# Performance work log

Measured on AMD Instinct MI355X. Metric: run time of the kernel, lower is better.

## Reference

```python
"""One inference step (DEPTH layers) of a hybrid decoder with parallel head groups per layer.

Per layer:
  h = RMSNorm(x); z = h @ w_in (one combined projection, columns split among head groups)
  group A: sliding-window (128) grouped-query softmax attention with per-head learned sinks,
           per-head RMS QK-norm, no positional encoding, banded 128-query blocks
  group B: multi-scale retention (per-head decay gamma_h = 1 - 2^(-5-h)), rotary on q/k,
           chunkwise-recurrent form, per-head RMS norm, swish output gate
  x = x + concat(A, B) @ w_out
  x = x + relu(RMSNorm(x) @ w_up)^2 @ w_down

Inputs:
  x_prompt    (BATCH, SEQ, D_MODEL)          positions 0..SEQ-1
  x_sample    (DEC_BATCH, DEC_SEQ, D_MODEL)  positions PAST_LEN..PAST_LEN+DEC_SEQ-1
  cache_k_win (DEPTH, DEC_BATCH, W, ATT_KV_HEADS, ATT_HEAD_DIM)  last W=min(WINDOW,PAST_LEN) keys (post QK-norm)
  cache_v_win (DEPTH, DEC_BATCH, W, ATT_KV_HEADS, ATT_HEAD_DIM)  last W values
  state_ret   (DEPTH, DEC_BATCH, RET_HEADS, RET_DK, RET_DV)      retention state at position PAST_LEN-1
  weights (leading DEPTH axis).
Returns tuple:
  (y_prompt (BATCH, SEQ, D_MODEL),
   y_sample (DEC_BATCH, DEC_SEQ, D_MODEL),
   new_k_win_prompt (DEPTH, BATCH, W, ATT_KV_HEADS, ATT_HEAD_DIM),
   new_v_win_prompt (DEPTH, BATCH, W, ATT_KV_HEADS, ATT_HEAD_DIM),
   new_state_ret_prompt (DEPTH, BATCH, RET_HEADS, RET_DK, RET_DV),
   new_k_win_sample (DEPTH, DEC_BATCH, W, ATT_KV_HEADS, ATT_HEAD_DIM),
   new_v_win_sample (DEPTH, DEC_BATCH, W, ATT_KV_HEADS, ATT_HEAD_DIM),
   new_state_ret_sample (DEPTH, DEC_BATCH, RET_HEADS, RET_DK, RET_DV))
"""
import jax, jax.numpy as jnp
from jax import lax

D_MODEL = 2048
BATCH = 1
SEQ = 8192
DEPTH = 1
DEC_BATCH = 128
DEC_SEQ = 1
PAST_LEN = 8192

ATT_HEADS = 16
ATT_KV_HEADS = 2
ATT_HEAD_DIM = 64
ATT_GROUP = ATT_HEADS // ATT_KV_HEADS
WINDOW = 128
BLOCK = WINDOW
RET_HEADS = 4
RET_DK = 256
RET_DV = 256
RET_CHUNK = 128
ROPE_BASE = 10000.0
D_FF = 4 * D_MODEL
EPS = 1e-6

ATT_WIDTH = ATT_HEADS * ATT_HEAD_DIM
KV_WIDTH = ATT_KV_HEADS * ATT_HEAD_DIM
RET_QK_WIDTH = RET_HEADS * RET_DK
RET_V_WIDTH = RET_HEADS * RET_DV
MIX_WIDTH = ATT_WIDTH + RET_V_WIDTH
IN_WIDTH = ATT_WIDTH + 2 * KV_WIDTH + 2 * RET_QK_WIDTH + 2 * RET_V_WIDTH
IN_SPLITS = (ATT_WIDTH,
             ATT_WIDTH + KV_WIDTH,
             ATT_WIDTH + 2 * KV_WIDTH,
             ATT_WIDTH + 2 * KV_WIDTH + RET_QK_WIDTH,
             ATT_WIDTH + 2 * KV_WIDTH + 2 * RET_QK_WIDTH,
             ATT_WIDTH + 2 * KV_WIDTH + 2 * RET_QK_WIDTH + RET_V_WIDTH)


def _rmsnorm(x, g):
    xf = x.astype(jnp.float32)
    var = jnp.mean(jnp.square(xf), axis=-1, keepdims=True)
    return (xf * lax.rsqrt(var + EPS) * g.astype(jnp.float32)).astype(x.dtype)


def _rotary(x, pos):
    half = x.shape[-1] // 2
    inv = ROPE_BASE ** (-jnp.arange(half, dtype=jnp.float32) / half)
    ang = pos.astype(jnp.float32)[:, None] * inv[None, :]
    cos = jnp.cos(ang)[None, :, None, :]
    sin = jnp.sin(ang)[None, :, None, :]
    xf = x.astype(jnp.float32)
    x1, x2 = xf[..., :half], xf[..., half:]
    return jnp.concatenate([x1 * cos - x2 * sin, x2 * cos + x1 * sin], axis=-1).astype(x.dtype)


def _sink_softmax(s, mask, sinks):
    s = jnp.where(mask, s, -jnp.inf)
    sk = sinks.astype(jnp.float32).reshape(ATT_KV_HEADS, ATT_GROUP)[:, :, None, None]
    m = jnp.maximum(jnp.max(s, axis=-1, keepdims=True), sk)
    p = jnp.exp(s - m)
    return p / (jnp.sum(p, axis=-1, keepdims=True) + jnp.exp(sk - m))


def _swa_prompt(q, k, v, sinks):
    B, L = q.shape[:2]
    nb = L // BLOCK
    qb = q.reshape(B, nb, BLOCK, ATT_KV_HEADS, ATT_GROUP, ATT_HEAD_DIM)
    kb = k.reshape(B, nb, BLOCK, ATT_KV_HEADS, ATT_HEAD_DIM)
    vb = v.reshape(B, nb, BLOCK, ATT_KV_HEADS, ATT_HEAD_DIM)
    shift = ((0, 0), (1, 0), (0, 0), (0, 0), (0, 0))
    kk = jnp.concatenate([jnp.pad(kb[:, :-1], shift), kb], axis=2)
    vv = jnp.concatenate([jnp.pad(vb[:, :-1], shift), vb], axis=2)
    s = jnp.einsum('bnikgd,bnjkd->bnkgij', qb, kk,
                   preferred_element_type=jnp.float32) * (ATT_HEAD_DIM ** -0.5)
    blk = jnp.arange(nb)[:, None]
    qpos = blk * BLOCK + jnp.arange(BLOCK)[None, :]
    kpos = (blk - 1) * BLOCK + jnp.arange(2 * BLOCK)[None, :]
    rel = qpos[:, :, None] - kpos[:, None, :]
    mask = (rel >= 0) & (rel <= WINDOW) & (kpos[:, None, :] >= 0)
    p = _sink_softmax(s, mask[None, :, None, None], sinks)
    o = jnp.einsum('bnkgij,bnjkd->bnikgd', p.astype(v.dtype), vv)
    wb = min(WINDOW, L)
    return o.reshape(B, L, ATT_WIDTH), k[:, L - wb:], v[:, L - wb:]


def _swa_decode(q, k, v, k_buf, v_buf, sinks):
    B, T = q.shape[:2]
    W = k_buf.shape[1]
    kk = jnp.concatenate([k_buf, k], axis=1)
    vv = jnp.concatenate([v_buf, v], axis=1)
    qg = q.reshape(B, T, ATT_KV_HEADS, ATT_GROUP, ATT_HEAD_DIM)
    s = jnp.einsum('btkgd,bjkd->bkgtj', qg, kk,
                   preferred_element_type=jnp.float32) * (ATT_HEAD_DIM ** -0.5)
    qpos = PAST_LEN + jnp.arange(T)
    kpos = jnp.concatenate([PAST_LEN - W + jnp.arange(W), PAST_LEN + jnp.arange(T)])
    rel = qpos[:, None] - kpos[None, :]
    mask = (rel >= 0) & (rel <= WINDOW)
    p = _sink_softmax(s, mask[None, None, None], sinks)
    o = jnp.einsum('bkgtj,bjkd->btkgd', p.astype(v.dtype), vv)
    return o.reshape(B, T, ATT_WIDTH), kk[:, T:], vv[:, T:]


def _retention(q, k, v, s0):
    B, L = q.shape[:2]
    C = RET_CHUNK if L % RET_CHUNK == 0 else L
    n = L // C
    log_g = jnp.log1p(-jnp.exp2(-5.0 - jnp.arange(RET_HEADS, dtype=jnp.float32)))
    idx = jnp.arange(C, dtype=jnp.float32)
    rel = idx[:, None] - idx[None, :]
    dmask = jnp.where(rel[None] >= 0,
                      jnp.exp(log_g[:, None, None] * jnp.maximum(rel, 0.0)[None]), 0.0)
    qc = q.reshape(B, n, C, RET_HEADS, RET_DK)
    kc = k.reshape(B, n, C, RET_HEADS, RET_DK)
    vc = v.reshape(B, n, C, RET_HEADS, RET_DV)
    att = jnp.einsum('bnihd,bnjhd->bnhij', qc, kc) * dmask
    o_intra = jnp.einsum('bnhij,bnjhv->bnihv', att, vc)
    k_dec = kc * jnp.exp(log_g[None, :] * (C - 1.0 - idx)[:, None])[None, None, :, :, None]
    kv = jnp.einsum('bnjhd,bnjhv->bnhdv', k_dec, vc)
    chunk_decay = jnp.exp(log_g * C)[:, None, None]

    def step(s, kv_n):
        return chunk_decay * s + kv_n, s

    s_final, s_prev = lax.scan(step, s0, jnp.moveaxis(kv, 1, 0))
    s_prev = jnp.moveaxis(s_prev, 0, 1)
    q_dec = qc * jnp.exp(log_g[None, :] * (idx + 1.0)[:, None])[None, None, :, :, None]
    o_inter = jnp.einsum('bnihd,bnhdv->bnihv', q_dec, s_prev)
    return (o_intra + o_inter).reshape(B, L, RET_HEADS, RET_DV), s_final


def _layer(x, pos, k_buf, v_buf, s0, ln1_g, w_in, q_norm_g, k_norm_g, attn_sinks,
           ret_norm_g, w_out, ln2_g, w_up, w_down):
    B, L, _ = x.shape
    h = _rmsnorm(x, ln1_g)
    z = h @ w_in
    aq, ak, av, rq, rk, rv, rg = jnp.split(z, IN_SPLITS, axis=-1)
    aq = _rmsnorm(aq.reshape(B, L, ATT_HEADS, ATT_HEAD_DIM), q_norm_g)
    ak = _rmsnorm(ak.reshape(B, L, ATT_KV_HEADS, ATT_HEAD_DIM), k_norm_g)
    av = av.reshape(B, L, ATT_KV_HEADS, ATT_HEAD_DIM)
    if k_buf is None:
        a_out, k_new, v_new = _swa_prompt(aq, ak, av, attn_sinks)
    else:
        a_out, k_new, v_new = _swa_decode(aq, ak, av, k_buf, v_buf, attn_sinks)
    rq = _rotary(rq.reshape(B, L, RET_HEADS, RET_DK), pos)
    rk = _rotary(rk.reshape(B, L, RET_HEADS, RET_DK), pos)
    rv = rv.reshape(B, L, RET_HEADS, RET_DV)
    r_o, s_new = _retention(rq.astype(jnp.float32),
                            rk.astype(jnp.float32) * (RET_DK ** -0.5),
                            rv.astype(jnp.float32), s0.astype(jnp.float32))
    r_o = _rmsnorm(r_o, ret_norm_g.reshape(RET_HEADS, RET_DV)).reshape(B, L, RET_V_WIDTH)
    r_out = r_o.astype(x.dtype) * jax.nn.silu(rg)
    x = x + jnp.concatenate([a_out, r_out], axis=-1) @ w_out
    h2 = _rmsnorm(x, ln2_g)
    x = x + jnp.square(jax.nn.relu(h2 @ w_up)) @ w_down
    return x, k_new, v_new, s_new.astype(x.dtype)


def setup_inputs(seed: int = 0) -> dict:
    key = jax.random.key(seed)
    ks = jax.random.split(key, 16)
    wb = min(WINDOW, PAST_LEN)
    f32 = jnp.float32
    nrm = lambda k, shape, scale: jax.random.normal(k, shape, f32) * scale
    return {
        'x_prompt': nrm(ks[0], (BATCH, SEQ, D_MODEL), 1.0),
        'x_sample': nrm(ks[1], (DEC_BATCH, DEC_SEQ, D_MODEL), 1.0),
        'cache_k_win': nrm(ks[2], (DEPTH, DEC_BATCH, wb, ATT_KV_HEADS, ATT_HEAD_DIM), 1.0),
        'cache_v_win': nrm(ks[3], (DEPTH, DEC_BATCH, wb, ATT_KV_HEADS, ATT_HEAD_DIM), 1.0),
        'state_ret': nrm(ks[4], (DEPTH, DEC_BATCH, RET_HEADS, RET_DK, RET_DV), 0.3),
        'ln1_g': 1.0 + nrm(ks[5], (DEPTH, D_MODEL), 0.02),
        'w_in': nrm(ks[6], (DEPTH, D_MODEL, IN_WIDTH), D_MODEL ** -0.5),
        'q_norm_g': 1.0 + nrm(ks[7], (DEPTH, ATT_HEAD_DIM), 0.02),
        'k_norm_g': 1.0 + nrm(ks[8], (DEPTH, ATT_HEAD_DIM), 0.02),
        'attn_sinks': nrm(ks[9], (DEPTH, ATT_HEADS), 0.5),
        'ret_norm_g': 1.0 + nrm(ks[10], (DEPTH, RET_V_WIDTH), 0.02),
        'w_out': nrm(ks[11], (DEPTH, MIX_WIDTH, D_MODEL), MIX_WIDTH ** -0.5),
        'ln2_g': 1.0 + nrm(ks[12], (DEPTH, D_MODEL), 0.02),
        'w_up': nrm(ks[13], (DEPTH, D_MODEL, D_FF), D_MODEL ** -0.5),
        'w_down': nrm(ks[14], (DEPTH, D_FF, D_MODEL), D_FF ** -0.5),
    }


def reference(x_prompt, x_sample, cache_k_win, cache_v_win, state_ret, ln1_g, w_in, q_norm_g,
              k_norm_g, attn_sinks, ret_norm_g, w_out, ln2_g, w_up, w_down):
    pos_p = jnp.arange(x_prompt.shape[1], dtype=jnp.int32)
    pos_s = PAST_LEN + jnp.arange(x_sample.shape[1], dtype=jnp.int32)
    yp, ys = x_prompt, x_sample
    kp_l, vp_l, sp_l, ks_l, vs_l, ss_l = [], [], [], [], [], []
    s0_p = jnp.zeros((x_prompt.shape[0], RET_HEADS, RET_DK, RET_DV), jnp.float32)
    for l in range(DEPTH):
        w = (ln1_g[l], w_in[l], q_norm_g[l], k_norm_g[l], attn_sinks[l], ret_norm_g[l],
             w_out[l], ln2_g[l], w_up[l], w_down[l])
        yp, kp, vp, sp = _layer(yp, pos_p, None, None, s0_p, *w)
        ys, kn, vn, sn = _layer(ys, pos_s, cache_k_win[l], cache_v_win[l], state_ret[l], *w)
        kp_l.append(kp); vp_l.append(vp); sp_l.append(sp)
        ks_l.append(kn); vs_l.append(vn); ss_l.append(sn)
    return (yp, ys, jnp.stack(kp_l), jnp.stack(vp_l), jnp.stack(sp_l),
            jnp.stack(ks_l), jnp.stack(vs_l), jnp.stack(ss_l))
```

## Files before the change

### kernel.hip

```cpp
#include <hip/hip_runtime.h>
#include <hip/hip_cooperative_groups.h>
#include <cstdio>
#include <cstdint>
namespace cg = cooperative_groups;

#ifndef DUPMASK
#define DUPMASK 0
#endif
#define DI __device__ __forceinline__
#define LAS __attribute__((address_space(3)))
typedef float f32x2 __attribute__((ext_vector_type(2)));
typedef float f32x16 __attribute__((ext_vector_type(16)));
typedef short s16x4 __attribute__((ext_vector_type(4)));
typedef unsigned u32x2 __attribute__((ext_vector_type(2)));
typedef __bf16 bf16x2v __attribute__((ext_vector_type(2)));

constexpr int DM = 2048, LP = 8192, NS = 128, MR = LP + NS  , MP = 8448  ;
constexpr int INW = 5376, FF = 8192;
constexpr int C_AQ = 0, C_AK = 1024, C_AV = 1152, C_RQ = 1280, C_RK = 2304, C_RV = 3328, C_RG = 4352;
constexpr float EPS = 1e-6f;

DI unsigned pk2(float lo, float hi) { f32x2 v = {lo, hi}; return __builtin_bit_cast(unsigned, __builtin_convertvector(v, bf16x2v)); }
DI float bflo(unsigned u) { return __uint_as_float(u << 16); }
DI float bfhi(unsigned u) { return __uint_as_float(u & 0xffff0000u); }
// ... 349 lines not shown
        const bf16_t* p = src + (size_t)(2 * tp) * INW + dg * 8;
        const u32x4 a = *(const u32x4*)p, b = *(const u32x4*)(p + INW);
#pragma unroll
        for (int e = 0; e < 8; ++e) {
            const unsigned lo = (e & 1) ? (a[e >> 1] >> 16) : (a[e >> 1] & 0xffffu), hi = (e & 1) ? (b[e >> 1] & 0xffff0000u) : (b[e >> 1] << 16);
            *(LAS unsigned*)(img + (dg * 8 + e) * 264 + tp * 4) = lo | hi;
        }
    }
}

DI void ret_step1(LAS unsigned char* lds, const bf16_t* Z, float* KV, int n, int h, int tid) {
    LAS unsigned char* Kt = lds; LAS unsigned char* Vt = lds + 256 * 264;
    const int lane = tid & 63, wid = tid >> 6, r = lane & 31, hh = lane >> 5;
    stage_T128x256(Kt, Z + (size_t)(n * 128) * INW + C_RK + h * 256, tid);
    stage_T128x256(Vt, Z + (size_t)(n * 128) * INW + C_RV + h * 256, tid);
    __syncthreads();
    f32x16 acc[8];
#pragma unroll
    for (int i = 0; i < 8; ++i) acc[i] = zero16();
    const int dv0 = wid * 32;
#pragma unroll 2
    for (int s = 0; s < 8; ++s) {
        const LAS unsigned char* pa = Vt + (dv0 + r) * 264 + (16 * s + 8 * hh) * 2;
        const bf16x8 A = cat4(*(const LAS s16x4*)pa, *(const LAS s16x4*)(pa + 8));
#pragma unroll
        for (int dt = 0; dt < 8; ++dt) {
            const LAS unsigned char* pb = Kt + (dt * 32 + r) * 264 + (16 * s + 8 * hh) * 2;
            const bf16x8 B = cat4(*(const LAS s16x4*)pb, *(const LAS s16x4*)(pb + 8));
            acc[dt] = MFMA32(A, B, acc[dt]);
        }
    }
    float* out = KV + ((size_t)(n * 4 + h) * 256 + dv0) * 256;
#pragma unroll
    for (int dt = 0; dt < 8; ++dt)
#pragma unroll
        for (int i = 0; i < 16; ++i) out[(size_t)crow(i, hh) * 256 + dt * 32 + r] = acc[dt][i];
    __syncthreads();
}

DI void ret_scan(const float* KV, bf16_t* SP, float* o_state, int gt, int nthreads) {
    for (int e = gt; e < 65536; e += nthreads) {
        const int h = e >> 14, dv = (e >> 6) & 255, dk4 = (e & 63) * 4;
        const float lg = log1pf(-exp2f(-5.0f - (float)h)), Dc = __expf(128.0f * lg), c1 = __expf(127.0f * lg);
        const size_t base = ((size_t)(h * 256 + dv)) * 256 + dk4;
        f32x4 s = {0.f, 0.f, 0.f, 0.f};
        for (int n0 = 0; n0 < 64; n0 += 8) {
            f32x4 kv[8];
#pragma unroll
            for (int u = 0; u < 8; ++u) kv[u] = *(const f32x4*)(KV + (size_t)(n0 + u) * 262144 + base);
#pragma unroll
            for (int u = 0; u < 8; ++u) { u32x2 o; o.x = pk2(s[0], s[1]); o.y = pk2(s[2], s[3]); *(u32x2*)(SP + (size_t)(n0 + u) * 262144 + base) = o; s = s * Dc + kv[u] * c1; }
        }
#pragma unroll
        for (int j = 0; j < 4; ++j) o_state[((size_t)(h * 256 + dk4 + j)) * 256 + dv] = s[j];
    }
}

DI float silu_f(float x) { return x / (1.0f + __expf(-x)); }

DI void ret_step2(LAS unsigned char* lds, const bf16_t* Z, const bf16_t* SP, bf16_t* MIX, const float* rng, int n, int h, int tid) {
    LAS unsigned char* Kr = lds; LAS unsigned char* Vt = lds + 128 * 528; LAS float* red = (LAS float*)(lds + 128 * 528 + 256 * 264);
    const int lane = tid & 63, wid = tid >> 6, r = lane & 31, hh = lane >> 5;
    const bf16_t* zc = Z + (size_t)(n * 128) * INW;
#pragma unroll
    for (int k = 0; k < 8; ++k) { const int it = k * 512 + tid, row = it >> 5, c = it & 31;
        *(LAS u32x4*)(Kr + row * 528 + c * 16) = *(const u32x4*)(zc + (size_t)row * INW + C_RK + h * 256 + c * 8); }
    stage_T128x256(Vt, zc + C_RV + h * 256, tid);
    const int it_ = wid >> 1, dh = wid & 1;
    bf16x8 qf[16];
    { const bf16_t* qp = zc + (size_t)(32 * it_ + r) * INW + C_RQ + h * 256 + 8 * hh;
#pragma unroll
      for (int s = 0; s < 16; ++s) qf[s] = *(const bf16x8*)(qp + 16 * s); }
    f32x16 acc[4];
#pragma unroll
    for (int i = 0; i < 4; ++i) acc[i] = zero16();
    { const bf16_t* sp = SP + ((size_t)(n * 4 + h) * 256 + 128 * dh + r) * 256 + 8 * hh;
#pragma unroll
      for (int dt = 0; dt < 4; ++dt)
#pragma unroll
          for (int s = 0; s < 16; ++s) { const bf16x8 A = *(const bf16x8*)(sp + (size_t)dt * 32 * 256 + 16 * s); acc[dt] = MFMA32(A, qf[s], acc[dt]); } }
    const float gm = gamma_of(h);
#pragma unroll
    for (int dt = 0; dt < 4; ++dt) acc[dt] = acc[dt] * gm;
    __syncthreads();
    for (int jt = 0; jt <= it_; ++jt) {
        f32x16 X = zero16();
#pragma unroll
        for (int s = 0; s < 16; ++s) { const bf16x8 A = *(const LAS bf16x8*)(Kr + (32 * jt + r) * 528 + (16 * s + 8 * hh) * 2); X = MFMA32(A, qf[s], X); }
        if (jt == it_) {
#pragma unroll
            for (int i = 0; i < 16; ++i) X[i] = (crow(i, hh) > r) ? 0.f : X[i];
        }
#pragma unroll
        for (int s2 = 0; s2 < 2; ++s2) { const bf16x8 xs = pack8(X, s2);
#pragma unroll
            for (int dt = 0; dt < 4; ++dt) { const LAS unsigned char* pa = Vt + (128 * dh + 32 * dt + r) * 264 + (32 * jt + 16 * s2 + 4 * hh) * 2;
                const bf16x8 A = cat4(*(const LAS s16x4*)pa, *(const LAS s16x4*)(pa + 16)); acc[dt] = MFMA32(A, xs, acc[dt]); } }
    }
    float ss = 0.f;
#pragma unroll
    for (int dt = 0; dt < 4; ++dt)
#pragma unroll
        for (int i = 0; i < 16; ++i) ss += acc[dt][i] * acc[dt][i];
    ss += __shfl_xor(ss, 32);
    if (hh == 0) red[wid * 32 + r] = ss;
    __syncthreads();
    const float rstd = rsqrtf((red[wid * 32 + r] + red[(wid ^ 1) * 32 + r]) * (1.0f / 256.0f) + EPS);
    const size_t token = (size_t)n * 128 + 32 * it_ + r;
#pragma unroll
    for (int dt = 0; dt < 4; ++dt)
#pragma unroll
        for (int g4 = 0; g4 < 4; ++g4) {
            const int dv = 128 * dh + 32 * dt + 8 * g4 + 4 * hh;
            const u32x2 gz = *(const u32x2*)(Z + token * INW + C_RG + h * 256 + dv);
            const f32x4 gn = *(const f32x4*)(rng + h * 256 + dv);
            const float y0 = acc[dt][4 * g4 + 0] * rstd * gn[0] * silu_f(bflo(gz.x)), y1 = acc[dt][4 * g4 + 1] * rstd * gn[1] * silu_f(bfhi(gz.x));
            const float y2 = acc[dt][4 * g4 + 2] * rstd * gn[2] * silu_f(bflo(gz.y)), y3 = acc[dt][4 * g4 + 3] * rstd * gn[3] * silu_f(bfhi(gz.y));
            u32x2 o; o.x = pk2(y0, y1); o.y = pk2(y2, y3);
            *(u32x2*)(MIX + token * DM + 1024 + h * 256 + dv) = o;
        }
    __syncthreads();
}

DI void ret_decode_unit(LAS unsigned char* lds, const bf16_t* Z, const float* S0, float* S1, bf16_t* MIX, const float* rng, int b, int h, int tid) {
    LAS float* qv = (LAS float*)lds; LAS float* red = qv + 768;
    const int lane = tid & 63, wid = tid >> 6;
    const bf16_t* zrow = Z + (size_t)(LP + b) * INW;
    if (tid < 256) { qv[tid] = bf2f(zrow[C_RQ + h * 256 + tid]); qv[256 + tid] = bf2f(zrow[C_RK + h * 256 + tid]); qv[512 + tid] = bf2f(zrow[C_RV + h * 256 + tid]); }
    __syncthreads();
    const float gm = gamma_of(h);
    const f32x4 v4 = *(const LAS f32x4*)(qv + 512 + 4 * lane);
    f32x4 acc = {0.f, 0.f, 0.f, 0.f};
    const size_t off = ((size_t)(b * 4 + h) * 256 + wid * 32) * 256 + 4 * lane;
    const float* s0 = S0 + off; float* s1 = S1 + off;
#pragma unroll 1
    for (int rr = 0; rr < 32; rr += 8) {
        f32x4 s[8];
#pragma unroll
        for (int u = 0; u < 8; ++u) s[u] = __builtin_nontemporal_load((const f32x4*)(s0 + (size_t)(rr + u) * 256));
#pragma unroll
        for (int u = 0; u < 8; ++u) { const int dk = wid * 32 + rr + u; const float kk = qv[256 + dk], qq = qv[dk];
            const f32x4 sn = s[u] * gm + v4 * kk; __builtin_nontemporal_store(sn, (f32x4*)(s1 + (size_t)(rr + u) * 256)); acc += sn * qq; }
    }
    *(LAS f32x4*)(red + wid * 256 + 4 * lane) = acc;
    __syncthreads();
    if (wid == 0) {
        f32x4 o = {0.f, 0.f, 0.f, 0.f};
#pragma unroll
        for (int w = 0; w < 8; ++w) o += *(const LAS f32x4*)(red + w * 256 + 4 * lane);
        const float ssq = wave_sum((o[0] * o[0] + o[1] * o[1]) + (o[2] * o[2] + o[3] * o[3]));
        const float rstd = rsqrtf(ssq * (1.0f / 256.0f) + EPS);
        const u32x2 gz = *(const u32x2*)(zrow + C_RG + h * 256 + 4 * lane);
        const f32x4 gn = *(const f32x4*)(rng + h * 256 + 4 * lane);
        u32x2 y; y.x = pk2(o[0] * rstd * gn[0] * silu_f(bflo(gz.x)), o[1] * rstd * gn[1] * silu_f(bfhi(gz.x)));
        y.y = pk2(o[2] * rstd * gn[2] * silu_f(bflo(gz.y)), o[3] * rstd * gn[3] * silu_f(bfhi(gz.y)));
        *(u32x2*)(MIX + (size_t)(LP + b) * DM + 1024 + h * 256 + 4 * lane) = y;
    }
    __syncthreads();
}

DI void attn_prompt_unit(LAS unsigned char* lds, const bf16_t* Z, bf16_t* MIX, const float* gq, const float* gk, const float* sinks, float* o_k, float* o_v, int nb, int kh, int hf, int tid) {
    LAS unsigned char* Kn = lds; LAS unsigned char* Vt = lds + 256 * 144;
    const int lane = tid & 63, wid = tid >> 6, r = lane & 31, hh = lane >> 5;
    {
        const int row = tid >> 1, half = tid & 1; const int tok = (nb - 1) * 128 + row;
        u32x4 v[4];
#pragma unroll
        for (int c = 0; c < 4; ++c) v[c] = (u32x4){0u, 0u, 0u, 0u};
        if (tok >= 0) {
#pragma unroll
            for (int c = 0; c < 4; ++c) v[c] = *(const u32x4*)(Z + (size_t)tok * INW + C_AK + kh * 64 + half * 32 + c * 8);
        }
        float f[32]; float ss = 0.f;
#pragma unroll
        for (int c = 0; c < 4; ++c)
#pragma unroll
            for (int e = 0; e < 4; ++e) { f[c * 8 + 2 * e] = bflo(v[c][e]); f[c * 8 + 2 * e + 1] = bfhi(v[c][e]); }
#pragma unroll
        for (int e = 0; e < 32; ++e) ss += f[e] * f[e];
        ss += __shfl_xor(ss, 1);
        const float rstd = rsqrtf(ss * (1.0f / 64.0f) + EPS);
#pragma unroll
        for (int c = 0; c < 8; ++c) { const f32x4 g = *(const f32x4*)(gk + half * 32 + c * 4);
#pragma unroll
            for (int e = 0; e < 4; ++e) f[c * 4 + e] *= rstd * g[e]; }
#pragma unroll
        for (int c = 0; c < 4; ++c) { u32x4 w; w.x = pk2(f[c * 8], f[c * 8 + 1]); w.y = pk2(f[c * 8 + 2], f[c * 8 + 3]); w.z = pk2(f[c * 8 + 4], f[c * 8 + 5]); w.w = pk2(f[c * 8 + 6], f[c * 8 + 7]);
            *(LAS u32x4*)(Kn + row * 144 + half * 64 + c * 16) = w; }
        if (nb == 63 && hf == 0 && row >= 128) { float* o = o_k + ((size_t)(row - 128) * 2 + kh) * 64 + half * 32;
#pragma unroll
            for (int c = 0; c < 8; ++c) *(f32x4*)(o + c * 4) = (f32x4){f[c * 4], f[c * 4 + 1], f[c * 4 + 2], f[c * 4 + 3]}; }
    }
#pragma unroll
    for (int k = 0; k < 2; ++k) {
        const int it = k * 512 + tid, kpl = it & 15, dgl = (it >> 4) & 3, rest = it >> 6, dg = dgl + 4 * (rest & 1), kp = kpl + 16 * (rest >> 1);
        const int tok0 = (nb - 1) * 128 + 2 * kp;
        u32x4 a = {0u, 0u, 0u, 0u}, b = {0u, 0u, 0u, 0u};
        if (tok0 >= 0) { const bf16_t* p = Z + (size_t)tok0 * INW + C_AV + kh * 64 + dg * 8; a = *(const u32x4*)p; b = *(const u32x4*)(p + INW); }
#pragma unroll
        for (int e = 0; e < 8; ++e) {
            const unsigned lo = (e & 1) ? (a[e >> 1] >> 16) : (a[e >> 1] & 0xffffu), hi = (e & 1) ? (b[e >> 1] & 0xffff0000u) : (b[e >> 1] << 16);
            *(LAS unsigned*)(Vt + (dg * 8 + e) * 520 + kp * 4) = lo | hi;
        }
        if (nb == 63 && hf == 0 && kp >= 64) { float* o = o_v + ((size_t)(2 * kp - 128) * 2 + kh) * 64 + dg * 8;
#pragma unroll
            for (int e = 0; e < 4; ++e) { o[2 * e] = bflo(a[e]); o[2 * e + 1] = bfhi(a[e]); o[128 + 2 * e] = bflo(b[e]); o[128 + 2 * e + 1] = bfhi(b[e]); } }
    }
    __syncthreads();
    const int hq = kh * 8 + 4 * hf + (wid >> 1), qh = wid & 1;
    const float sink = sinks[hq];
#pragma unroll 1
    for (int qq = 0; qq < 2; ++qq) {
        const int qi = 2 * qh + qq; const size_t tokq = (size_t)nb * 128 + 32 * qi + r;
        bf16x8 qf[4];
        {   const bf16_t* qp = Z + tokq * INW + hq * 64 + 8 * hh;
            u32x4 raw[4]; float ss = 0.f;
#pragma unroll
            for (int s = 0; s < 4; ++s) { raw[s] = *(const u32x4*)(qp + 16 * s);
#pragma unroll
                for (int e = 0; e < 4; ++e) { const float lo = bflo(raw[s][e]), hi = bfhi(raw[s][e]); ss += lo * lo + hi * hi; } }
            ss += __shfl_xor(ss, 32);
            const float rstd = rsqrtf(ss * (1.0f / 64.0f) + EPS) * 0.125f;
#pragma unroll
            for (int s = 0; s < 4; ++s) { const f32x4 g0 = *(const f32x4*)(gq + 16 * s + 8 * hh), g1 = *(const f32x4*)(gq + 16 * s + 8 * hh + 4); u32x4 w;
                w.x = pk2(bflo(raw[s].x) * rstd * g0[0], bfhi(raw[s].x) * rstd * g0[1]); w.y = pk2(bflo(raw[s].y) * rstd * g0[2], bfhi(raw[s].y) * rstd * g0[3]);
                w.z = pk2(bflo(raw[s].z) * rstd * g1[0], bfhi(raw[s].z) * rstd * g1[1]); w.w = pk2(bflo(raw[s].w) * rstd * g1[2], bfhi(raw[s].w) * rstd * g1[3]);
                qf[s] = __builtin_bit_cast(bf16x8, w); }
        }
        f32x16 X[5];
#pragma unroll
        for (int t = 0; t < 5; ++t) { X[t] = zero16();
#pragma unroll
            for (int s = 0; s < 4; ++s) { const bf16x8 A = *(const LAS bf16x8*)(Kn + (32 * (qi + t) + r) * 144 + (16 * s + 8 * hh) * 2); X[t] = MFMA32(A, qf[s], X[t]); } }
        const int ii = 32 * qi + r;
        float m = -1e30f;
#pragma unroll
        for (int t = 0; t < 5; ++t)
#pragma unroll
            for (int i = 0; i < 16; ++i) { const int jj = 32 * (qi + t) + crow(i, hh); const bool ok = (jj >= ii) && (jj <= ii + 128) && (nb > 0 || jj >= 128);
                X[t][i] = ok ? X[t][i] : -1e30f; m = fmaxf(m, X[t][i]); }
        m = fmaxf(m, __shfl_xor(m, 32)); m = fmaxf(m, sink);
        float sum = 0.f;
#pragma unroll
        for (int t = 0; t < 5; ++t)
#pragma unroll
            for (int i = 0; i < 16; ++i) { const float p = __expf(X[t][i] - m); X[t][i] = p; sum += p; }
        sum += __shfl_xor(sum, 32);
        const float inv = 1.0f / (sum + __expf(sink - m));
        f32x16 o[2]; o[0] = zero16(); o[1] = zero16();
#pragma unroll
        for (int t = 0; t < 5; ++t)
#pragma unroll
            for (int s2 = 0; s2 < 2; ++s2) { const bf16x8 xs = pack8(X[t], s2);
#pragma unroll
                for (int dt = 0; dt < 2; ++dt) { const LAS unsigned char* pa = Vt + (32 * dt + r) * 520 + (32 * (qi + t) + 16 * s2 + 4 * hh) * 2;
                    const bf16x8 A = cat4(*(const LAS s16x4*)pa, *(const LAS s16x4*)(pa + 16)); o[dt] = MFMA32(A, xs, o[dt]); } }
#pragma unroll
        for (int dt = 0; dt < 2; ++dt)
#pragma unroll
            for (int g4 = 0; g4 < 4; ++g4) { u32x2 w; w.x = pk2(o[dt][4 * g4] * inv, o[dt][4 * g4 + 1] * inv); w.y = pk2(o[dt][4 * g4 + 2] * inv, o[dt][4 * g4 + 3] * inv);
                *(u32x2*)(MIX + tokq * DM + hq * 64 + 32 * dt + 8 * g4 + 4 * hh) = w; }
    }
    __syncthreads();
}

DI void attn_decode_unit(LAS unsigned char* lds, const bf16_t* Z, const float* ck, const float* cv, bf16_t* MIX, const float* gq, const float* gk, const float* sinks, float* o_k, float* o_v, int b, int kh, int tid) {
    LAS float* Kc = (LAS float*)lds; LAS float* Vc = Kc + 129 * 65; LAS float* qs = Vc + 129 * 64; LAS float* pw = qs + 512;
    const int lane = tid & 63, wid = tid >> 6;
#pragma unroll
    for (int k = 0; k < 4; ++k) {
        const int it = k * 512 + tid, w = it >> 4, c4 = (it & 15) * 4;
        const size_t src = ((size_t)(b * 128 + w) * 2 + kh) * 64 + c4;
        const f32x4 k4 = *(const f32x4*)(ck + src), v4 = *(const f32x4*)(cv + src);
#pragma unroll
        for (int e = 0; e < 4; ++e) { Kc[w * 65 + c4 + e] = k4[e]; Vc[w * 64 + c4 + e] = v4[e]; }
        if (w >= 1) { const size_t dst = ((size_t)(b * 128 + w - 1) * 2 + kh) * 64 + c4; *(f32x4*)(o_k + dst) = k4; *(f32x4*)(o_v + dst) = v4; }
    }
    const bf16_t* zrow = Z + (size_t)(LP + b) * INW;
    const size_t dnew = ((size_t)(b * 128 + 127) * 2 + kh) * 64 + lane;
    if (wid == 0) { const float kx = bf2f(zrow[C_AK + kh * 64 + lane]); const float ss = wave_sum(kx * kx); const float kn = kx * rsqrtf(ss * (1.0f / 64.0f) + EPS) * gk[lane];
        Kc[128 * 65 + lane] = kn; o_k[dnew] = kn; }
    if (wid == 1) { const float vx = bf2f(zrow[C_AV + kh * 64 + lane]); Vc[128 * 64 + lane] = vx; o_v[dnew] = vx; }
    const int hq = kh * 8 + wid;
    { const float qx = bf2f(zrow[hq * 64 + lane]); const float ss = wave_sum(qx * qx); qs[wid * 64 + lane] = qx * rsqrtf(ss * (1.0f / 64.0f) + EPS) * gq[lane] * 0.125f; }
    __syncthreads();
    float s1 = 0.f, s2 = 0.f;
#pragma unroll 8
    for (int d = 0; d < 64; ++d) { const float q = qs[wid * 64 + d]; s1 += q * Kc[lane * 65 + d]; s2 += q * Kc[(lane + 64) * 65 + d]; }
    const float s3 = wave_sum(qs[wid * 64 + lane] * Kc[128 * 65 + lane]);
    const float sink = sinks[hq];
    const float m = fmaxf(wave_max(fmaxf(s1, s2)), fmaxf(s3, sink));
    const float p1 = __expf(s1 - m), p2 = __expf(s2 - m), p3 = __expf(s3 - m);
    const float denom = wave_sum(p1 + p2) + p3 + __expf(sink - m);
    pw[wid * 132 + lane] = p1; pw[wid * 132 + 64 + lane] = p2; if (lane == 0) pw[wid * 132 + 128] = p3;
    __syncthreads();
    float o = 0.f;
#pragma unroll 3
    for (int j = 0; j < 129; ++j) o += pw[wid * 132 + j] * Vc[j * 64 + lane];
    MIX[(size_t)(LP + b) * DM + hq * 64 + lane] = (bf16_t)(pk2(o / denom, 0.f) & 0xffffu);
    __syncthreads();
}

template <class Epi>
DI void skinny_unit(LAS unsigned char* lds, const bf16_t* A, const bf16_t* Wt, int K, int unit, const Epi& E, int tid) {
    const int lane = tid & 63, wid = tid >> 6, r = lane & 31, hh = lane >> 5;
    const int c0 = (unit >> 1) * 32, r0 = (unit & 1) * 64;
    const int kw = K >> 3;
    const bf16_t* pa = A + (size_t)(r0 + r) * K + wid * kw + 8 * hh;
    const bf16_t* pb = Wt + (size_t)(c0 + r) * K + wid * kw + 8 * hh;
    const size_t a1o = (size_t)32 * K;
    f32x16 acc0 = zero16(), acc1 = zero16();
    bf16x8 b[4], a0[4], a1[4];
#pragma unroll
    for (int s = 0; s < 4; ++s) { b[s] = *(const bf16x8*)(pb + 16 * s); a0[s] = *(const bf16x8*)(pa + 16 * s); a1[s] = *(const bf16x8*)(pa + a1o + 16 * s); }
    for (int k = 64; k < kw; k += 64) {
        bf16x8 nb[4], na0[4], na1[4];
#pragma unroll
        for (int s = 0; s < 4; ++s) { nb[s] = *(const bf16x8*)(pb + k + 16 * s); na0[s] = *(const bf16x8*)(pa + k + 16 * s); na1[s] = *(const bf16x8*)(pa + a1o + k + 16 * s); }
#pragma unroll
        for (int s = 0; s < 4; ++s) { acc0 = MFMA32(a0[s], b[s], acc0); acc1 = MFMA32(a1[s], b[s], acc1); }
#pragma unroll
        for (int s = 0; s < 4; ++s) { b[s] = nb[s]; a0[s] = na0[s]; a1[s] = na1[s]; }
    }
#pragma unroll
    for (int s = 0; s < 4; ++s) { acc0 = MFMA32(a0[s], b[s], acc0); acc1 = MFMA32(a1[s], b[s], acc1); }
    LAS float* red = (LAS float*)lds;
#pragma unroll
    for (int i = 0; i < 16; ++i) { red[(wid * 64 + crow(i, hh)) * 32 + r] = acc0[i]; red[(wid * 64 + 32 + crow(i, hh)) * 32 + r] = acc1[i]; }
    __syncthreads();
    const int row = tid >> 3, c4 = (tid & 7) * 4;
    f32x4 s = {0.f, 0.f, 0.f, 0.f};
#pragma unroll
    for (int w = 0; w < 8; ++w) s += *(const LAS f32x4*)(red + (w * 64 + row) * 32 + c4);
    E(r0 + row, c0 + c4, s);
    __syncthreads();
}
struct SkOut { const float* xs; float* X1s; bf16_t* XGs; const float* g2;
    DI void operator()(int row, int col, f32x4 a) const { const f32x4 v = a + *(const f32x4*)(xs + (size_t)row * DM + col); *(f32x4*)(X1s + (size_t)row * DM + col) = v;
        const f32x4 g = *(const f32x4*)(g2 + col); u32x2 o; o.x = pk2(v[0] * g[0], v[1] * g[1]); o.y = pk2(v[2] * g[2], v[3] * g[3]); *(u32x2*)(XGs + (size_t)row * DM + col) = o; } };
struct SkUp { bf16_t* Us;
    DI void operator()(int row, int col, f32x4 a) const {
#pragma unroll
        for (int e = 0; e < 4; ++e) { a[e] = fmaxf(a[e], 0.f); a[e] *= a[e]; }
        u32x2 o; o.x = pk2(a[0], a[1]); o.y = pk2(a[2], a[3]); *(u32x2*)(Us + (size_t)row * FF + col) = o; } };
struct SkDown { float* Ys; const float* r2s;
    DI void operator()(int row, int col, f32x4 a) const { float* p = Ys + (size_t)row * DM + col; *(f32x4*)p = *(const f32x4*)p + a * r2s[row]; } };

#define RLX_AGENT __ATOMIC_RELAXED, __HIP_MEMORY_SCOPE_AGENT
#define XB_TMO      128
#define XB_XCNT(j)  (256  + 64 * (j))
#define XB_XSUB(j)  (1280 + 64 * (j))
#define XB_XGEN(j)  (2304 + 64 * (j))
#define XB_TOP      3328
#define XB_TOPGEN   3392
#define XCD_BAR_WORDS 3456
#define XB_SPIN_CAP (1u << 18)

__device__ __forceinline__ unsigned xb_ld(unsigned* p)              { return __hip_atomic_load(p, __ATOMIC_RELAXED, __HIP_MEMORY_SCOPE_AGENT); }
__device__ __forceinline__ unsigned xb_add(unsigned* p, unsigned v) { return __hip_atomic_fetch_add(p, v, __ATOMIC_RELAXED, __HIP_MEMORY_SCOPE_AGENT); }
__device__ __forceinline__ unsigned xb_xcc_id() { return (unsigned)__builtin_amdgcn_s_getreg((3 << 11) | 20) & 0xFu; }
#define XB_SPIN(cond, bar) do { unsigned _sp = 0; while (cond) { __builtin_amdgcn_s_sleep(1); \
    if ((++_sp & 255u) == 0u) { if (xb_ld(&(bar)[XB_TMO])) break; if (_sp > XB_SPIN_CAP) { atomicAdd(&(bar)[XB_TMO], 1u); break; } } } } while (0)

struct XcdBarrier {
    unsigned* bar; unsigned x;
    volatile LAS unsigned* st;
};

__device__ __forceinline__ XcdBarrier xcd_barrier_post(unsigned* bar, volatile LAS unsigned* st) {
    XcdBarrier b; b.bar = bar; b.x = xb_xcc_id(); b.st = st;
    if (threadIdx.x == 0) (void)xb_add(&bar[XB_XCNT(b.x)], 1u);
    return b;
}
__device__ __forceinline__ void xcd_barrier_complete(unsigned* bar, unsigned x, unsigned& nloc, unsigned& nx) {
    const unsigned G = gridDim.x * gridDim.y * gridDim.z;
    unsigned sum, cnt, mine, sp = 0u;
    for (;;) {
        sum = 0u; cnt = 0u; mine = 0u;
#pragma unroll
        for (unsigned j = 0; j < 16; ++j) { const unsigned c = xb_ld(&bar[XB_XCNT(j)]); sum += c; cnt += (c > 0u) ? 1u : 0u; mine = (j == x) ? c : mine; }
        if (sum == G) break;
        __builtin_amdgcn_s_sleep(1);
        if ((++sp & 255u) == 0u) { if (xb_ld(&bar[XB_TMO])) break; if (sp > XB_SPIN_CAP) { atomicAdd(&bar[XB_TMO], 1u); break; } }
    }
    nloc = mine > 0u ? mine : 1u; nx = cnt > 0u ? cnt : 1u;
}

__device__ __forceinline__ void xcd_barrier(const XcdBarrier& b) {
    asm volatile("s_waitcnt vmcnt(0)" ::: "memory");
    __syncthreads();
    if (threadIdx.x == 0) {
        unsigned* bar = b.bar;
        __builtin_amdgcn_s_waitcnt(0);
        unsigned nloc = b.st[0], nx = b.st[1];
        if (nloc == 0u) { xcd_barrier_complete(bar, b.x, nloc, nx); b.st[0] = nloc; b.st[1] = nx; }
        const unsigned old = xb_add(&bar[XB_XSUB(b.x)], 1u);
        const unsigned gen = old / nloc;
        if (old + 1u == (gen + 1u) * nloc) {
            __builtin_amdgcn_fence(__ATOMIC_RELEASE, "agent");
            asm volatile("s_waitcnt vmcnt(0)" ::: "memory");
            const unsigned og = xb_add(&bar[XB_TOP], 1u);
            const unsigned tg = og / nx;
            if (og + 1u == (tg + 1u) * nx) xb_add(&bar[XB_TOPGEN], 1u);
            else XB_SPIN(xb_ld(&bar[XB_TOPGEN]) == tg, bar);
            __builtin_amdgcn_fence(__ATOMIC_ACQUIRE, "agent");
            xb_add(&bar[XB_XGEN(b.x)], 1u);
            asm volatile("s_waitcnt vmcnt(0)" ::: "memory");
        } else {
            XB_SPIN(xb_ld(&bar[XB_XGEN(b.x)]) == gen, bar);
            __builtin_amdgcn_fence(__ATOMIC_ACQUIRE, "agent");
            asm volatile("s_waitcnt vmcnt(0)" ::: "memory");
        }
    }
    __syncthreads();
}

struct Args { const float* in[15]; float* out; unsigned char* ws; int ph_lo, ph_hi; };
constexpr int NPH = 8;

__global__ void __launch_bounds__(512, 2) fwd_kernel(Args a) {
    extern __shared__ __attribute__((aligned(16))) unsigned char lds_raw[];
    LAS unsigned char* lds = (LAS unsigned char*)lds_raw;
    cg::grid_group grid = cg::this_grid();
    const int tid = threadIdx.x, lane = tid & 63, wid = __builtin_amdgcn_readfirstlane(tid >> 6);
    const int G = gridDim.x, bx = blockIdx.x;
    unsigned char* ws = a.ws; float* out = a.out;
    const float* x_p = a.in[0]; const float* x_s = a.in[1]; const float* cache_k = a.in[2]; const float* cache_v = a.in[3]; const float* state0 = a.in[4];
    const float* ln1_g = a.in[5]; const float* w_in = a.in[6]; const float* gq = a.in[7]; const float* gk = a.in[8]; const float* sinks = a.in[9];
    const float* rng = a.in[10]; const float* w_out = a.in[11]; const float* ln2_g = a.in[12]; const float* w_up = a.in[13]; const float* w_dn = a.in[14];
    bf16_t* WIN = (bf16_t*)(ws + WS_WIN); bf16_t* WOUT = (bf16_t*)(ws + WS_WOUT); bf16_t* WUP = (bf16_t*)(ws + WS_WUP); bf16_t* WDN = (bf16_t*)(ws + WS_WDN);
    bf16_t* H1 = (bf16_t*)(ws + WS_H1); bf16_t* XG = H1; bf16_t* MIX = (bf16_t*)(ws + WS_MIX); bf16_t* Z = (bf16_t*)(ws + WS_Z); bf16_t* U = (bf16_t*)(ws + WS_U);
    float* PART = (float*)(ws + WS_PART); float* RSTD2 = (float*)(ws + WS_RSTD2); float* KV = (float*)(ws + WS_KV); bf16_t* SP = (bf16_t*)(ws + WS_SP);
    const int lo = a.ph_lo, hi = a.ph_hi;
#define IN(k) (lo <= (k) && (k) < hi)
    volatile LAS unsigned* MISC = (volatile LAS unsigned*)(lds + LDS_BYTES - 64);
    if (tid < 16) MISC[tid] = 0u;
    __syncthreads();
    const XcdBarrier bar = xcd_barrier_post((unsigned*)ws + 1024, MISC + 8);
    if (lo > hi) grid.sync();
#define SEAM(k) do { if (IN(k) && IN((k) + 1)) xcd_barrier(bar); } while (0)

    if (IN(0)) for (int rep_ = 0; rep_ < 1 + ((DUPMASK >> 0) & 1); ++rep_) { if (rep_) xcd_barrier(bar);
        LAS float* scr = (LAS float*)(lds + wid * 17408);
        const int gw = bx * 8 + wid, NGW = G * 8;
        constexpr int I_IN = (DM / 64) * (INW / 32);
        p0_convert(ResIn{w_in, WIN}, gw, NGW, I_IN, scr, lane);
        for (int m = gw; m < MP; m += NGW) {
            if (m < MR) rms_row(m < LP ? x_p + (size_t)m * DM : x_s + (size_t)(m - LP) * DM, ln1_g, H1 + (size_t)m * DM, lane);
            else {
#pragma unroll
                for (int j = 0; j < 8; ++j) *((u32x2*)(H1 + (size_t)m * DM) + lane + 64 * j) = (u32x2){0u, 0u};
            }
        }
    }
    SEAM(0);
    if (IN(1)) for (int rep_ = 0; rep_ < 1 + ((DUPMASK >> 1) & 1); ++rep_) { if (rep_) xcd_barrier(bar);
        pg8::Gemm g{H1, WIN, MP, INW, DM}; pg8::StaticOrder S; S.init(MP, INW, G, bx);
        pg8::EpiIn E{Z};
        pg8::gemm_phase<pg8::EpiIn, pg8::StaticOrder, true, true>(lds, g, S, E);
        {
            constexpr int NT = (MP / 256) * (INW / 256); const int rounds = (NT + G - 1) / G, first_idle = NT - (rounds - 1) * G;
            const int nidle = (first_idle < G) ? (G - first_idle) : G, me = (first_idle < G) ? (bx - first_idle) : bx;
            if (me >= 0) {
                LAS float* scr = (LAS float*)(lds + wid * 17408);
                constexpr int I_OUT = (DM / 64) * (DM / 32), I_UP = (DM / 64) * (FF / 32), I_DN = (FF / 64) * (DM / 32);
                p0_convert(ResRest{w_out, w_up, w_dn, WOUT, WUP, WDN}, me * 8 + wid, nidle * 8, I_OUT + I_UP + I_DN, scr, lane);
            }
        }
    }
    SEAM(1);
    if (IN(2)) for (int rep_ = 0; rep_ < 1 + ((DUPMASK >> 2) & 1); ++rep_) { if (rep_) xcd_barrier(bar);
        for (int u = bx; u < 256; u += G) ret_step1(lds, Z, KV, u >> 2, u & 3, tid);
        for (int u = bx; u < 256; u += G) attn_prompt_unit(lds, Z, MIX, gq, gk, sinks, out + O_KP, out + O_VP, u >> 2, (u >> 1) & 1, u & 1, tid);
        for (int u = bx; u < 256; u += G) attn_decode_unit(lds, Z, cache_k, cache_v, MIX, gq, gk, sinks, out + O_KS, out + O_VS, u >> 1, u & 1, tid);
    }
    SEAM(2);
    if (IN(3)) for (int rep_ = 0; rep_ < 1 + ((DUPMASK >> 3) & 1); ++rep_) { if (rep_) xcd_barrier(bar);
        ret_scan(KV, SP, out + O_SP, bx * 512 + tid, G * 512);
        if (G == 256) {
            if (bx < 128) ret_decode_unit(lds, Z, state0, out + O_SS, MIX, rng, bx >> 2, bx & 3, tid);
            else for (int j = 0; j < 3; ++j) { const int u = 128 + 3 * (bx - 128) + j; ret_decode_unit(lds, Z, state0, out + O_SS, MIX, rng, u >> 2, u & 3, tid); }
        } else for (int u = bx; u < 512; u += G) ret_decode_unit(lds, Z, state0, out + O_SS, MIX, rng, u >> 2, u & 3, tid);
    }
    SEAM(3);
    if (IN(4)) for (int rep_ = 0; rep_ < 1 + ((DUPMASK >> 4) & 1); ++rep_) { if (rep_) xcd_barrier(bar);
        for (int u = bx; u < 256; u += G) ret_step2(lds, Z, SP, MIX, rng, u >> 2, u & 3, tid);
    }
    SEAM(4);
    if (IN(5)) for (int rep_ = 0; rep_ < 1 + ((DUPMASK >> 5) & 1); ++rep_) { if (rep_) xcd_barrier(bar);
        pg8::Gemm g{MIX, WOUT, LP, DM, DM}; pg8::StaticOrder S; S.init(LP, DM, G, bx);
        pg8::EpiOut E{x_p, x_s, out + O_Y, XG, ln2_g, PART};
        pg8::gemm_phase<pg8::EpiOut, pg8::StaticOrder, true, true>(lds, g, S, E);
        const SkOut SE{x_s, out + O_Y + (size_t)LP * DM, XG + (size_t)LP * DM, ln2_g};
        for (int u = G - 1 - bx; u < 2 * (DM / 32); u += G) skinny_unit(lds, MIX + (size_t)LP * DM, WOUT, DM, u, SE, tid);
    }
    SEAM(5);
    if (IN(6)) for (int rep_ = 0; rep_ < 1 + ((DUPMASK >> 6) & 1); ++rep_) { if (rep_) xcd_barrier(bar);
        for (int row = bx + G * tid; row < LP; row += G * 512) { float s = 0.f;
#pragma unroll
            for (int j = 0; j < 8; ++j) { const f32x4 p = *(const f32x4*)(PART + (size_t)row * 32 + 4 * j); s += (p[0] + p[1]) + (p[2] + p[3]); }
            RSTD2[row] = 1.0f / (s * (1.0f / DM) + EPS); }
        for (int row = LP + bx * 8 + wid; row < MR; row += G * 8) {
            const float* xr = out + O_Y + (size_t)row * DM; float s = 0.f;
#pragma unroll
            for (int j = 0; j < 8; ++j) { const f32x4 v = *((const f32x4*)xr + lane + 64 * j); s += (v[0] * v[0] + v[1] * v[1]) + (v[2] * v[2] + v[3] * v[3]); }
            s = wave_sum(s); if (lane == 0) RSTD2[row] = 1.0f / (s * (1.0f / DM) + EPS); }
        pg8::Gemm g{XG, WUP, LP, FF, DM}; pg8::StaticOrder S; S.init(LP, FF, G, bx);
        pg8::EpiUp E{U};
        pg8::gemm_phase<pg8::EpiUp, pg8::StaticOrder, true, true>(lds, g, S, E);
        const SkUp SE{U + (size_t)LP * FF};
        for (int u = bx; u < 2 * (FF / 32); u += G) skinny_unit(lds, XG + (size_t)LP * DM, WUP, DM, u, SE, tid);
    }
    SEAM(6);
    if (IN(7)) {
        pg8::Gemm g{U, WDN, LP, DM, FF}; pg8::StaticOrder S; S.init(LP, DM, G, bx);
        pg8::EpiDown E{out + O_Y, RSTD2};
        pg8::gemm_phase<pg8::EpiDown, pg8::StaticOrder, true, true>(lds, g, S, E);
        const SkDown SE{out + O_Y + (size_t)LP * DM, RSTD2 + LP};
        for (int u = G - 1 - bx; u < 2 * (DM / 32); u += G) skinny_unit(lds, U + (size_t)LP * FF, WDN, FF, u, SE, tid);
    }
#undef IN
#undef SEAM
}

#ifndef N_LAUNCHES
#define N_LAUNCHES 1
#endif
extern "C" void kernel_launch(void* const* d_in, const int* in_sizes, int n_in, void* d_out, int out_size, void* d_ws, size_t ws_size, hipStream_t stream) {
    static int grid = 0;
    if (grid == 0) {
        if (n_in != 15 || (size_t)out_size != O_END || ws_size < WS_END) { fprintf(stderr, "kernel_launch: unexpected shapes (n_in %d out %d ws %zu)\n", n_in, out_size, ws_size); grid = -1; return; }
        int dev = 0, cus = 0, per_cu = 0;
        (void)hipGetDevice(&dev); (void)hipDeviceGetAttribute(&cus, hipDeviceAttributeMultiprocessorCount, dev);
        if (hipFuncSetAttribute((const void*)fwd_kernel, hipFuncAttributeMaxDynamicSharedMemorySize, LDS_BYTES) != hipSuccess) { fprintf(stderr, "kernel_launch: hipFuncSetAttribute failed\n"); grid = -1; return; }
        (void)hipOccupancyMaxActiveBlocksPerMultiprocessor(&per_cu, (const void*)fwd_kernel, 512, LDS_BYTES);
        (void)hipGetLastError();
        if (per_cu < 1) { fprintf(stderr, "kernel_launch: occupancy query says %d blocks per CU\n", per_cu); }
        grid = cus > 0 ? cus : 256;
    }
    if (grid < 0) return;
    if (hipMemsetAsync(d_ws, 0, 65536, stream) != hipSuccess) { fprintf(stderr, "kernel_launch: memset failed\n"); return; }
    Args a{};
    for (int i = 0; i < 15; ++i) a.in[i] = (const float*)d_in[i];
    a.out = (float*)d_out; a.ws = (unsigned char*)d_ws;
    if (N_LAUNCHES == 1) {
        a.ph_lo = 0; a.ph_hi = NPH;
        void* args[] = {&a};
        hipError_t e = hipLaunchCooperativeKernel((const void*)fwd_kernel, dim3(grid), dim3(512), args, LDS_BYTES, stream);
        if (e != hipSuccess) fprintf(stderr, "cooperative launch failed: %s (grid %d)\n", hipGetErrorString(e), grid);
    } else {
        for (int p = 0; p < NPH; ++p) { a.ph_lo = p; a.ph_hi = p + 1; hipLaunchKernelGGL(fwd_kernel, dim3(grid), dim3(512), LDS_BYTES, stream, a); }
    }
}
```

Measured before the change: 998.0 us.

## Restructure skinny decode GEMMs to cover all rows per unit and split-K the down projection

The skinny GEMM unit for the decode rows now covers all 128 rows per 32-column group (four MFMA tiles sharing each weight fragment) instead of splitting rows into two halves. Weight reads are no longer duplicated across row halves, and loads use a three-stage register pipeline over a fixed 2048-wide K slice. The down-projection decode GEMM is split four ways along K into fp32 slabs, and a new phase sums the slabs and applies the residual with the norm scale. This adds an extra grid barrier phase and slab traffic in exchange for more parallel units in the long-K GEMM.

```diff
diff --git a/kernel.hip b/kernel.hip
--- a/kernel.hip
+++ b/kernel.hip
@@ -675,37 +675,40 @@
 }
 
 template <class Epi>
-DI void skinny_unit(LAS unsigned char* lds, const bf16_t* A, const bf16_t* Wt, int K, int unit, const Epi& E, int tid) {
+DI void skinny_unit(LAS unsigned char* lds, const bf16_t* A, const bf16_t* Wt, int K, int cgi, int k0, const Epi& E, int tid) {
     const int lane = tid & 63, wid = tid >> 6, r = lane & 31, hh = lane >> 5;
-    const int c0 = (unit >> 1) * 32, r0 = (unit & 1) * 64;
-    const int kw = K >> 3;
-    const bf16_t* pa = A + (size_t)(r0 + r) * K + wid * kw + 8 * hh;
-    const bf16_t* pb = Wt + (size_t)(c0 + r) * K + wid * kw + 8 * hh;
-    const size_t a1o = (size_t)32 * K;
-    f32x16 acc0 = zero16(), acc1 = zero16();
-    bf16x8 b[4], a0[4], a1[4];
-#pragma unroll
-    for (int s = 0; s < 4; ++s) { b[s] = *(const bf16x8*)(pb + 16 * s); a0[s] = *(const bf16x8*)(pa + 16 * s); a1[s] = *(const bf16x8*)(pa + a1o + 16 * s); }
-    for (int k = 64; k < kw; k += 64) {
-        bf16x8 nb[4], na0[4], na1[4];
-#pragma unroll
-        for (int s = 0; s < 4; ++s) { nb[s] = *(const bf16x8*)(pb + k + 16 * s); na0[s] = *(const bf16x8*)(pa + k + 16 * s); na1[s] = *(const bf16x8*)(pa + a1o + k + 16 * s); }
-#pragma unroll
-        for (int s = 0; s < 4; ++s) { acc0 = MFMA32(a0[s], b[s], acc0); acc1 = MFMA32(a1[s], b[s], acc1); }
-#pragma unroll
-        for (int s = 0; s < 4; ++s) { b[s] = nb[s]; a0[s] = na0[s]; a1[s] = na1[s]; }
-    }
-#pragma unroll
-    for (int s = 0; s < 4; ++s) { acc0 = MFMA32(a0[s], b[s], acc0); acc1 = MFMA32(a1[s], b[s], acc1); }
+    const int c0 = cgi * 32;
+    const bf16_t* pa = A + (size_t)r * K + k0 + wid * 256 + 8 * hh;
+    const bf16_t* pb = Wt + (size_t)(c0 + r) * K + k0 + wid * 256 + 8 * hh;
+    const size_t rs = (size_t)32 * K;
+    f32x16 acc[4];
+#pragma unroll
+    for (int i = 0; i < 4; ++i) acc[i] = zero16();
+    bf16x8 fb[3][2], fa[3][2][4];
+#define SK_LOAD(buf, c) do { _Pragma("unroll") for (int s = 0; s < 2; ++s) { fb[buf][s] = *(const bf16x8*)(pb + 32 * (c) + 16 * s); \
+        _Pragma("unroll") for (int mt = 0; mt < 4; ++mt) fa[buf][s][mt] = *(const bf16x8*)(pa + mt * rs + 32 * (c) + 16 * s); } } while (0)
+#define SK_MMA(buf) do { _Pragma("unroll") for (int s = 0; s < 2; ++s) _Pragma("unroll") for (int mt = 0; mt < 4; ++mt) acc[mt] = MFMA32(fa[buf][s][mt], fb[buf][s], acc[mt]); } while (0)
+    SK_LOAD(0, 0); SK_LOAD(1, 1);
+    SK_LOAD(2, 2); SK_MMA(0);
+    SK_LOAD(0, 3); SK_MMA(1);
+    SK_LOAD(1, 4); SK_MMA(2);
+    SK_LOAD(2, 5); SK_MMA(0);
+    SK_LOAD(0, 6); SK_MMA(1);
+    SK_LOAD(1, 7); SK_MMA(2);
+    SK_MMA(0); SK_MMA(1);
+#undef SK_LOAD
+#undef SK_MMA
     LAS float* red = (LAS float*)lds;
 #pragma unroll
-    for (int i = 0; i < 16; ++i) { red[(wid * 64 + crow(i, hh)) * 32 + r] = acc0[i]; red[(wid * 64 + 32 + crow(i, hh)) * 32 + r] = acc1[i]; }
-    __syncthreads();
-    const int row = tid >> 3, c4 = (tid & 7) * 4;
-    f32x4 s = {0.f, 0.f, 0.f, 0.f};
-#pragma unroll
-    for (int w = 0; w < 8; ++w) s += *(const LAS f32x4*)(red + (w * 64 + row) * 32 + c4);
-    E(r0 + row, c0 + c4, s);
+    for (int mt = 0; mt < 4; ++mt)
+#pragma unroll
+        for (int i = 0; i < 16; ++i) red[(wid * 128 + mt * 32 + crow(i, hh)) * 32 + r] = acc[mt][i];
+    __syncthreads();
+    const int row = tid >> 2, c8 = (tid & 3) * 8;
+    f32x4 sa = {0.f, 0.f, 0.f, 0.f}, sb = {0.f, 0.f, 0.f, 0.f};
+#pragma unroll
+    for (int w = 0; w < 8; ++w) { sa += *(const LAS f32x4*)(red + (w * 128 + row) * 32 + c8); sb += *(const LAS f32x4*)(red + (w * 128 + row) * 32 + c8 + 4); }
+    E(row, c0 + c8, sa); E(row, c0 + c8 + 4, sb);
     __syncthreads();
 }
 struct SkOut { const float* xs; float* X1s; bf16_t* XGs; const float* g2;
@@ -716,8 +719,8 @@
 #pragma unroll
         for (int e = 0; e < 4; ++e) { a[e] = fmaxf(a[e], 0.f); a[e] *= a[e]; }
         u32x2 o; o.x = pk2(a[0], a[1]); o.y = pk2(a[2], a[3]); *(u32x2*)(Us + (size_t)row * FF + col) = o; } };
-struct SkDown { float* Ys; const float* r2s;
-    DI void operator()(int row, int col, f32x4 a) const { float* p = Ys + (size_t)row * DM + col; *(f32x4*)p = *(const f32x4*)p + a * r2s[row]; } };
+struct SkSlab { float* slab;
+    DI void operator()(int row, int col, f32x4 a) const { *(f32x4*)(slab + (size_t)row * DM + col) = a; } };
 
 #define RLX_AGENT __ATOMIC_RELAXED, __HIP_MEMORY_SCOPE_AGENT
 #define XB_TMO      128
@@ -789,7 +792,7 @@
 }
 
 struct Args { const float* in[15]; float* out; unsigned char* ws; int ph_lo, ph_hi; };
-constexpr int NPH = 8;
+constexpr int NPH = 9;
 
 __global__ void __launch_bounds__(512, 2) fwd_kernel(Args a) {
     extern __shared__ __attribute__((aligned(16))) unsigned char lds_raw[];
@@ -803,7 +806,7 @@
     const float* rng = a.in[10]; const float* w_out = a.in[11]; const float* ln2_g = a.in[12]; const float* w_up = a.in[13]; const float* w_dn = a.in[14];
     bf16_t* WIN = (bf16_t*)(ws + WS_WIN); bf16_t* WOUT = (bf16_t*)(ws + WS_WOUT); bf16_t* WUP = (bf16_t*)(ws + WS_WUP); bf16_t* WDN = (bf16_t*)(ws + WS_WDN);
     bf16_t* H1 = (bf16_t*)(ws + WS_H1); bf16_t* XG = H1; bf16_t* MIX = (bf16_t*)(ws + WS_MIX); bf16_t* Z = (bf16_t*)(ws + WS_Z); bf16_t* U = (bf16_t*)(ws + WS_U);
-    float* PART = (float*)(ws + WS_PART); float* RSTD2 = (float*)(ws + WS_RSTD2); float* KV = (float*)(ws + WS_KV); bf16_t* SP = (bf16_t*)(ws + WS_SP);
+    float* PART = (float*)(ws + WS_PART); float* RSTD2 = (float*)(ws + WS_RSTD2); float* KV = (float*)(ws + WS_KV); bf16_t* SP = (bf16_t*)(ws + WS_SP); float* SLAB = (float*)(ws + WS_SP);
     const int lo = a.ph_lo, hi = a.ph_hi;
 #define IN(k) (lo <= (k) && (k) < hi)
     volatile LAS unsigned* MISC = (volatile LAS unsigned*)(lds + LDS_BYTES - 64);
@@ -865,7 +868,7 @@
         pg8::EpiOut E{x_p, x_s, out + O_Y, XG, ln2_g, PART};
         pg8::gemm_phase<pg8::EpiOut, pg8::StaticOrder, true, true>(lds, g, S, E);
         const SkOut SE{x_s, out + O_Y + (size_t)LP * DM, XG + (size_t)LP * DM, ln2_g};
-        for (int u = G - 1 - bx; u < 2 * (DM / 32); u += G) skinny_unit(lds, MIX + (size_t)LP * DM, WOUT, DM, u, SE, tid);
+        for (int u = G - 1 - bx; u < DM / 32; u += G) skinny_unit(lds, MIX + (size_t)LP * DM, WOUT, DM, u, 0, SE, tid);
     }
     SEAM(5);
     if (IN(6)) for (int rep_ = 0; rep_ < 1 + ((DUPMASK >> 6) & 1); ++rep_) { if (rep_) xcd_barrier(bar);
@@ -882,15 +885,22 @@
         pg8::EpiUp E{U};
         pg8::gemm_phase<pg8::EpiUp, pg8::StaticOrder, true, true>(lds, g, S, E);
         const SkUp SE{U + (size_t)LP * FF};
-        for (int u = bx; u < 2 * (FF / 32); u += G) skinny_unit(lds, XG + (size_t)LP * DM, WUP, DM, u, SE, tid);
+        for (int u = bx; u < FF / 32; u += G) skinny_unit(lds, XG + (size_t)LP * DM, WUP, DM, u, 0, SE, tid);
     }
     SEAM(6);
     if (IN(7)) {
         pg8::Gemm g{U, WDN, LP, DM, FF}; pg8::StaticOrder S; S.init(LP, DM, G, bx);
         pg8::EpiDown E{out + O_Y, RSTD2};
         pg8::gemm_phase<pg8::EpiDown, pg8::StaticOrder, true, true>(lds, g, S, E);
-        const SkDown SE{out + O_Y + (size_t)LP * DM, RSTD2 + LP};
-        for (int u = G - 1 - bx; u < 2 * (DM / 32); u += G) skinny_unit(lds, U + (size_t)LP * FF, WDN, FF, u, SE, tid);
+        for (int u = bx; u < 4 * (DM / 32); u += G) { const SkSlab SE{SLAB + (size_t)(u & 3) * NS * DM}; skinny_unit(lds, U + (size_t)LP * FF, WDN, FF, u >> 2, (u & 3) * 2048, SE, tid); }
+    }
+    SEAM(7);
+    if (IN(8)) {
+        for (int e = bx * 512 + tid; e < NS * DM / 4; e += G * 512) {
+            const int row = e >> 9; float* p = out + O_Y + (size_t)LP * DM + (size_t)e * 4;
+            const f32x4 s = (*(const f32x4*)(SLAB + (size_t)e * 4) + *(const f32x4*)(SLAB + (size_t)NS * DM + (size_t)e * 4)) + (*(const f32x4*)(SLAB + (size_t)2 * NS * DM + (size_t)e * 4) + *(const f32x4*)(SLAB + (size_t)3 * NS * DM + (size_t)e * 4));
+            *(f32x4*)p = *(const f32x4*)p + s * RSTD2[LP + row];
+        }
     }
 #undef IN
 #undef SEAM
```

Result: no change. 989.9 us (-0.8%).
